# Kernel optimization log

Hardware: AMD Instinct MI355X
Metric: run time of the kernel (lower is better)

The kernel has to match this reference:

```python
"""Hybrid chunk-causal streaming-encoder trunk (DEPTH layers).

Each layer: adaLN-modulated pre-RMSNorm -> one combined input projection whose columns are
partitioned among three parallel head groups (differential attention with ALiBi, multi-head
latent attention with decoupled rotary key, spatial-gating token MLP) -> concatenation over
head groups -> one output projection -> gated residual; then adaLN-modulated pre-RMSNorm ->
gated MLP with a causal depthwise convolution -> gated residual.

Inputs: x (BATCH, SEQ, D_MODEL) f32, c (BATCH, D_MODEL) f32, positions (BATCH, SEQ) int32,
per-layer parameters stacked on a leading DEPTH axis. Output: (BATCH, SEQ, D_MODEL).
"""
import math
import jax, jax.numpy as jnp
from jax import lax
import numpy as np

D_MODEL = 2048
BATCH = 2
SEQ = 8192
DEPTH = 4

CHUNK = 64
Q_BLOCK = 128
EPS = 1e-6

DA_HEADS = 6
DA_QK = 64
DA_V = 128
MLA_HEADS = 6
MLA_Q_RANK = 512
MLA_KV_RANK = 256
MLA_NOPE = 128
MLA_ROPE = 64
MLA_V = 128
ROPE_THETA = 10000.0
SG_GROUPS = 4
SG_CH = 128
SG_LEN = 128
D_FF = 5632
CONV_W = 3

DA_WIDTH = DA_HEADS * DA_V
MLA_WIDTH = MLA_HEADS * MLA_V
SG_WIDTH = SG_GROUPS * SG_CH
D_MIX = DA_WIDTH + MLA_WIDTH + SG_WIDTH

SPLITS = (DA_HEADS * 2 * DA_QK, DA_HEADS * 2 * DA_QK, DA_WIDTH,
          MLA_Q_RANK, MLA_KV_RANK, MLA_ROPE, SG_WIDTH, SG_WIDTH)
IN_COLS = sum(SPLITS)
SPLIT_IDX = tuple(int(i) for i in np.cumsum(SPLITS)[:-1])
ALIBI_SLOPES = tuple(2.0 ** (-8.0 * (h + 1) / DA_HEADS) for h in range(DA_HEADS))


def rms_norm(x, gain=None):
    xf = x.astype(jnp.float32)
    y = xf * lax.rsqrt(jnp.mean(xf * xf, axis=-1, keepdims=True) + EPS)
    if gain is not None:
        y = y * gain.astype(jnp.float32)
    return y.astype(x.dtype)


def rope_cos_sin(pos):
    half = MLA_ROPE // 2
    inv = ROPE_THETA ** (-jnp.arange(half, dtype=jnp.float32) / half)
    ang = pos.astype(jnp.float32)[..., None] * inv
    return jnp.cos(ang)[:, :, None, :], jnp.sin(ang)[:, :, None, :]


def apply_rope(x, cos, sin):
    xf = x.astype(jnp.float32)
    x1, x2 = jnp.split(xf, 2, axis=-1)
    return jnp.concatenate([x1 * cos - x2 * sin, x2 * cos + x1 * sin], axis=-1).astype(x.dtype)


def to_heads(t):
    return t.transpose(0, 2, 1, 3)


def chunk_causal_attention(qs, ks, v, coefs, alibi=None):
    '''out = sum_i coefs[i] * softmax(q_i k_i^T / sqrt(d) + bias) v under the block-causal
    chunk mask (key chunk <= query chunk). qs, ks: tuples of (B,H,S,dk); v: (B,H,S,dv);
    alibi: optional (slopes (H,), positions (B,S)). Queries are swept in Q_BLOCK blocks.'''
    B, H, S, _ = v.shape
    nb = S // Q_BLOCK
    scale = qs[0].shape[-1] ** -0.5
    key_chunk = jnp.arange(S) // CHUNK
    blocks = lambda t: t.reshape(B, H, nb, Q_BLOCK, t.shape[-1]).transpose(2, 0, 1, 3, 4)
    q_blocks = tuple(blocks(q) for q in qs)
    if alibi is not None:
        slopes, pos = alibi
        posf = pos.astype(jnp.float32)
        pos_blocks = posf.reshape(B, nb, Q_BLOCK).transpose(1, 0, 2)
    else:
        pos_blocks = jnp.zeros((nb, B, Q_BLOCK), jnp.float32)

    def step(args):
        qb, pb, ib = args
        q_chunk = (ib * Q_BLOCK + jnp.arange(Q_BLOCK)) // CHUNK
        mask = key_chunk[None, :] <= q_chunk[:, None]
        bias = 0.0
        if alibi is not None:
            dist = jnp.abs(pb[:, :, None] - posf[:, None, :])
            bias = -slopes[None, :, None, None] * dist[:, None]
        probs = 0.0
        for q_i, k_i, c_i in zip(qb, ks, coefs):
            s = jnp.einsum('bhqd,bhkd->bhqk', q_i, k_i).astype(jnp.float32) * scale + bias
            s = jnp.where(mask, s, -jnp.inf)
            probs = probs + c_i * jax.nn.softmax(s, axis=-1)
        return jnp.einsum('bhqk,bhkd->bhqd', probs.astype(v.dtype), v)

    out = lax.map(step, (q_blocks, pos_blocks, jnp.arange(nb)))
    return out.transpose(1, 2, 0, 3, 4).reshape(B, H, S, v.shape[-1])


def diff_attention(q, k, v, pos, slopes, q_gain, k_gain, lq1, lk1, lq2, lk2, head_gain, lam_init):
    B, S, _ = q.shape
    q = rms_norm(q.reshape(B, S, DA_HEADS, 2, DA_QK), q_gain)
    k = rms_norm(k.reshape(B, S, DA_HEADS, 2, DA_QK), k_gain)
    v = v.reshape(B, S, DA_HEADS, DA_V)
    lam = (jnp.exp(jnp.sum(lq1 * lk1)) - jnp.exp(jnp.sum(lq2 * lk2)) + lam_init).astype(jnp.float32)
    o = chunk_causal_attention(
        (to_heads(q[..., 0, :]), to_heads(q[..., 1, :])),
        (to_heads(k[..., 0, :]), to_heads(k[..., 1, :])),
        to_heads(v), (1.0, -lam), alibi=(slopes, pos))
    o = rms_norm(o, head_gain[:, None, :]) * (1.0 - lam_init)
    return o.transpose(0, 2, 1, 3).reshape(B, S, DA_WIDTH)


def latent_attention(q_a, kv_a, k_rope, cos, sin, q_a_gain, w_uq, kv_a_gain, w_ukv, q_gain, k_gain):
    B, S, _ = q_a.shape
    q = (rms_norm(q_a, q_a_gain) @ w_uq).reshape(B, S, MLA_HEADS, MLA_NOPE + MLA_ROPE)
    kv = (rms_norm(kv_a, kv_a_gain) @ w_ukv).reshape(B, S, MLA_HEADS, MLA_NOPE + MLA_V)
    k_nope, v = kv[..., :MLA_NOPE], kv[..., MLA_NOPE:]
    k_r = jnp.broadcast_to(k_rope[:, :, None, :], (B, S, MLA_HEADS, MLA_ROPE))
    k = jnp.concatenate([k_nope, k_r], axis=-1)
    q = rms_norm(q, q_gain)
    k = rms_norm(k, k_gain)
    q = jnp.concatenate([q[..., :MLA_NOPE], apply_rope(q[..., MLA_NOPE:], cos, sin)], axis=-1)
    k = jnp.concatenate([k[..., :MLA_NOPE], apply_rope(k[..., MLA_NOPE:], cos, sin)], axis=-1)
    o = chunk_causal_attention((to_heads(q),), (to_heads(k),), to_heads(v), (1.0,))
    return o.transpose(0, 2, 1, 3).reshape(B, S, MLA_WIDTH)


def spatial_gating(u, v, v_gain, w_s, b_s):
    B, S, _ = u.shape
    u = jax.nn.gelu(u).reshape(B, S, SG_GROUPS, SG_CH)
    v = rms_norm(jax.nn.gelu(v).reshape(B, S, SG_GROUPS, SG_CH), v_gain)
    v = v.reshape(B, S // SG_LEN, SG_LEN, SG_GROUPS, SG_CH)
    w = w_s * jnp.tril(jnp.ones((SG_LEN, SG_LEN), w_s.dtype))
    s = jnp.einsum('gts,bnsgc->bntgc', w, v) + b_s.T[None, None, :, :, None]
    return (u * s.reshape(B, S, SG_GROUPS, SG_CH)).reshape(B, S, SG_WIDTH)


def conv_ffn(h, w_up, conv_w, conv_b, w_down):
    a = h @ w_up
    S = a.shape[1]
    ap = jnp.pad(a, ((0, 0), (CONV_W - 1, 0), (0, 0)))
    y = conv_b + a * conv_w[CONV_W - 1]
    for j in range(CONV_W - 1):
        y = y + ap[:, j:j + S] * conv_w[j]
    g, val = jnp.split(y, 2, axis=-1)
    return (jax.nn.silu(g) * val) @ w_down


def setup_inputs(seed: int = 0) -> dict:
    key = jax.random.key(seed)
    keys = jax.random.split(key, 32)
    counter = [0]

    def nxt():
        k = keys[counter[0]]
        counter[0] += 1
        return k

    def nrm(shape, scale):
        return jax.random.normal(nxt(), shape, jnp.float32) * scale

    def gain(shape):
        return 1.0 + nrm(shape, 0.02)

    L, D = DEPTH, D_MODEL
    x = nrm((BATCH, SEQ, D), 1.0)
    c = nrm((BATCH, D), 1.0)
    offset = jax.random.randint(nxt(), (BATCH, 1), 0, 1024, jnp.int32)
    positions = offset + jnp.arange(SEQ, dtype=jnp.int32)[None, :]
    return {
        'x': x,
        'c': c,
        'positions': positions,
        'w_ada': nrm((L, D, 6 * D), 0.01),
        'b_ada': nrm((L, 6 * D), 0.01),
        'w_in': nrm((L, D, IN_COLS), D ** -0.5),
        'da_q_gain': gain((L, DA_QK)),
        'da_k_gain': gain((L, DA_QK)),
        'da_lq1': nrm((L, DA_QK), 0.1),
        'da_lk1': nrm((L, DA_QK), 0.1),
        'da_lq2': nrm((L, DA_QK), 0.1),
        'da_lk2': nrm((L, DA_QK), 0.1),
        'da_head_gain': gain((L, DA_HEADS, DA_V)),
        'mla_q_a_gain': gain((L, MLA_Q_RANK)),
        'mla_w_uq': nrm((L, MLA_Q_RANK, MLA_HEADS * (MLA_NOPE + MLA_ROPE)), MLA_Q_RANK ** -0.5),
        'mla_kv_a_gain': gain((L, MLA_KV_RANK)),
        'mla_w_ukv': nrm((L, MLA_KV_RANK, MLA_HEADS * (MLA_NOPE + MLA_V)), MLA_KV_RANK ** -0.5),
        'mla_q_gain': gain((L, MLA_NOPE + MLA_ROPE)),
        'mla_k_gain': gain((L, MLA_NOPE + MLA_ROPE)),
        'sg_v_gain': gain((L, SG_GROUPS, SG_CH)),
        'sg_w': nrm((L, SG_GROUPS, SG_LEN, SG_LEN), SG_LEN ** -0.5),
        'sg_b': gain((L, SG_GROUPS, SG_LEN)),
        'w_out': nrm((L, D_MIX, D), D_MIX ** -0.5),
        'ffn_w_up': nrm((L, D, 2 * D_FF), D ** -0.5),
        'ffn_conv_w': nrm((L, CONV_W, 2 * D_FF), CONV_W ** -0.5),
        'ffn_conv_b': nrm((L, 2 * D_FF), 0.01),
        'ffn_w_down': nrm((L, D_FF, D), D_FF ** -0.5),
    }


def reference(x, c, positions, w_ada, b_ada, w_in, da_q_gain, da_k_gain, da_lq1, da_lk1,
              da_lq2, da_lk2, da_head_gain, mla_q_a_gain, mla_w_uq, mla_kv_a_gain, mla_w_ukv,
              mla_q_gain, mla_k_gain, sg_v_gain, sg_w, sg_b, w_out, ffn_w_up, ffn_conv_w,
              ffn_conv_b, ffn_w_down):
    cond = jax.nn.silu(c)
    slopes = jnp.asarray(ALIBI_SLOPES, jnp.float32)
    cos, sin = rope_cos_sin(positions)
    for l in range(DEPTH):
        mod = (cond @ w_ada[l] + b_ada[l])[:, None, :]
        sh1, sc1, g1, sh2, sc2, g2 = jnp.split(mod, 6, axis=-1)
        h = rms_norm(x) * (1.0 + sc1) + sh1
        z = h @ w_in[l]
        da_q, da_k, da_v, q_a, kv_a, k_rope, sg_u, sg_v = jnp.split(z, SPLIT_IDX, axis=-1)
        lam_init = 0.8 - 0.6 * math.exp(-0.3 * l)
        out_a = diff_attention(da_q, da_k, da_v, positions, slopes, da_q_gain[l], da_k_gain[l],
                               da_lq1[l], da_lk1[l], da_lq2[l], da_lk2[l], da_head_gain[l], lam_init)
        out_b = latent_attention(q_a, kv_a, k_rope, cos, sin, mla_q_a_gain[l], mla_w_uq[l],
                                 mla_kv_a_gain[l], mla_w_ukv[l], mla_q_gain[l], mla_k_gain[l])
        out_c = spatial_gating(sg_u, sg_v, sg_v_gain[l], sg_w[l], sg_b[l])
        mix = jnp.concatenate([out_a, out_b, out_c], axis=-1) @ w_out[l]
        x = x + g1 * mix
        h = rms_norm(x) * (1.0 + sc2) + sh2
        x = x + g2 * conv_ffn(h, ffn_w_up[l], ffn_conv_w[l], ffn_conv_b[l], ffn_w_down[l])
    return x
```

## Files before the change

kernel.hip:

```cpp
#include <hip/hip_runtime.h>
#include <cstdio>
#include <cstdint>
#include <cmath>
#define GAS __attribute__((address_space(1)))
#define LAS __attribute__((address_space(3)))
namespace pg8 {
#define PG8_LAS __attribute__((address_space(3)))
typedef unsigned short bf16_t;
typedef short bf16x8 __attribute__((ext_vector_type(8)));
typedef float f32x4 __attribute__((ext_vector_type(4)));
typedef unsigned u32x4 __attribute__((ext_vector_type(4)));
constexpr int BM = 256, BK = 64, HALF = 128, HTB = HALF * BK * 2  , STAGE_BYTES = 8 * HTB, NXCD = 8, WGM = 8;

__host__ __device__ __forceinline__ int lds_byte(int r, int c) { const int st = (r >> 4) * 2 + (c >> 5), rr = r & 15, cc = c & 31, ob = rr * 64 + cc * 2; return st * 1024 + (ob ^ (((ob >> 9) & 1) << 5)); }
__host__ __device__ __forceinline__ void stage_rc(int b, int& R, int& C) { const int st = b / 1024, sb = b % 1024, swz = sb ^ (((sb >> 9) & 1) << 5); R = (st >> 1) * 16 + swz / 64; C = (st & 1) * 32 + (swz % 64) / 2; }
__host__ __device__ __forceinline__ int perm32(int rho) { const int n = rho >> 4, i = rho & 15; return 8 * (i >> 2) + 4 * n + (i & 3); }

struct Unit { int pm, pn; };
struct Gemm { const bf16_t* A; const bf16_t* Bt; int M, N, K; };

struct StaticOrder {
    int nM, nN, nwg, G, c;
    __host__ __device__ void init(int M, int N, int G_, int c_) { nM = M / BM; nN = N / BM; nwg = nM * nN; G = G_; c = c_; }
    __host__ __device__ bool next(int i, Unit& u) const {
// ... 285 lines not shown
#pragma unroll
            for (int m = 0; m < 4; ++m) { float* rowp = C + (size_t)(row0 + ai * HALF + m * 16) * ldc + col0;
#pragma unroll
                for (int bj = 0; bj < 2; ++bj)
#pragma unroll
                    for (int n = 0; n < 2; ++n) *(f32x4*)(rowp + bj * HALF + n * 16) = acc[ai][bj][m][n]; }
    }
};
struct EpiNull {
    static constexpr bool PERM = true, AFTER_DRAIN = false;
    float* C;
    __device__ __forceinline__ void operator()(const f32x4 (&acc)[2][2][4][2], const Unit& u, int wr, int wc, int fr, int fq) const {
        f32x4 s = {0.f, 0.f, 0.f, 0.f};
#pragma unroll
        for (int ai = 0; ai < 2; ++ai)
#pragma unroll
            for (int bj = 0; bj < 2; ++bj)
#pragma unroll
                for (int m = 0; m < 4; ++m)
#pragma unroll
                    for (int n = 0; n < 2; ++n) s += acc[ai][bj][m][n];
        C[(size_t)(u.pm * 44 + u.pn) * 512 + (wr * 4 + wc) * 64 + fq * 16 + fr] = (s[0] + s[1]) + (s[2] + s[3]);
    }
};
struct EpiResid {
    static constexpr bool PERM = false, AFTER_DRAIN = false;
    const float* xin; float* out; int ldc; const float* gate; int gate_stride;
    __device__ __forceinline__ void operator()(const f32x4 (&acc)[2][2][4][2], const Unit& u, int wr, int wc, int fr, int fq) const {
        const int row0 = u.pm * BM + wr * 64 + fr, col0 = u.pn * BM + wc * 32 + 4 * fq;
        const float* gp = gate + (size_t)((u.pm * BM) / SEQ) * gate_stride + col0;
        f32x4 gv[2][2];
#pragma unroll
        for (int bj = 0; bj < 2; ++bj)
#pragma unroll
            for (int n = 0; n < 2; ++n) gv[bj][n] = *(const f32x4*)(gp + bj * HALF + n * 16);
#pragma unroll
        for (int ai = 0; ai < 2; ++ai) {
            f32x4 xv[4][2][2];
#pragma unroll
            for (int m = 0; m < 4; ++m) { const size_t off = (size_t)(row0 + ai * HALF + m * 16) * ldc + col0;
#pragma unroll
                for (int bj = 0; bj < 2; ++bj)
#pragma unroll
                    for (int n = 0; n < 2; ++n) xv[m][bj][n] = *(const f32x4*)(xin + off + bj * HALF + n * 16); }
#pragma unroll
            for (int m = 0; m < 4; ++m) { const size_t off = (size_t)(row0 + ai * HALF + m * 16) * ldc + col0;
#pragma unroll
                for (int bj = 0; bj < 2; ++bj)
#pragma unroll
                    for (int n = 0; n < 2; ++n) *(f32x4*)(out + off + bj * HALF + n * 16) = xv[m][bj][n] + gv[bj][n] * acc[ai][bj][m][n]; }
        }
    }
};
struct EpiBf16S {
    static constexpr bool PERM = true, AFTER_DRAIN = false;
    bf16_t* O; int ldc;
    __device__ __forceinline__ void operator()(const f32x4 (&acc)[2][2][4][2], const Unit& u, int wr, int wc, int fr, int fq) const {
        const int row0 = u.pm * BM + wr * 64 + fr, col0 = u.pn * BM + wc * 32 + 8 * fq;
#pragma unroll
        for (int ai = 0; ai < 2; ++ai)
#pragma unroll
            for (int m = 0; m < 4; ++m) { bf16_t* rowp = O + (size_t)(row0 + ai * HALF + m * 16) * ldc + col0;
#pragma unroll
                for (int bj = 0; bj < 2; ++bj) { const f32x4 v0 = acc[ai][bj][m][0], v1 = acc[ai][bj][m][1]; u32x4 w;
                    w.x = cvt_pk_bf16(v0[0], v0[1]); w.y = cvt_pk_bf16(v0[2], v0[3]); w.z = cvt_pk_bf16(v1[0], v1[1]); w.w = cvt_pk_bf16(v1[2], v1[3]);
                    *(u32x4*)(rowp + bj * HALF) = w; } }
    }
};
template <int CTRL> __device__ __forceinline__ float dppf(float old, float src) { return __builtin_bit_cast(float, __builtin_amdgcn_update_dpp(__builtin_bit_cast(int, old), __builtin_bit_cast(int, src), CTRL, 0xF, 0xF, false)); }
struct EpiConvGate {
    static constexpr bool PERM = true, AFTER_DRAIN = false;
    bf16_t* U; float* EDGE; const float* cw; const float* cb;
    __device__ __forceinline__ void operator()(const f32x4 (&acc)[2][2][4][2], const Unit& u, int wr, int wc, int fr, int fq) const {
        const int ch0 = u.pn * 128 + wc * 32 + 8 * fq, rowb = u.pm * BM + wr * 64;
#pragma unroll
        for (int ai = 0; ai < 2; ++ai) { const int blk = (rowb + ai * HALF) >> 6;
            if (fr < 2) { float* e = EDGE + ((size_t)(blk * 4 + fr) * 2) * DFF + ch0;
#pragma unroll
                for (int bj = 0; bj < 2; ++bj) { *(f32x4*)(e + bj * DFF) = acc[ai][bj][0][0]; *(f32x4*)(e + bj * DFF + 4) = acc[ai][bj][0][1]; } }
            if (fr >= 14) { float* e = EDGE + ((size_t)(blk * 4 + fr - 12) * 2) * DFF + ch0;
#pragma unroll
                for (int bj = 0; bj < 2; ++bj) { *(f32x4*)(e + bj * DFF) = acc[ai][bj][3][0]; *(f32x4*)(e + bj * DFF + 4) = acc[ai][bj][3][1]; } }
        }
#pragma unroll
        for (int n = 0; n < 2; ++n) {
            const int ch = ch0 + 4 * n;
            f32x4 w[2][3], bb[2];
#pragma unroll
            for (int bj = 0; bj < 2; ++bj) { bb[bj] = *(const f32x4*)(cb + bj * DFF + ch);
#pragma unroll
                for (int j = 0; j < 3; ++j) w[bj][j] = *(const f32x4*)(cw + (size_t)j * (2 * DFF) + bj * DFF + ch); }
#pragma unroll
            for (int ai = 0; ai < 2; ++ai)
#pragma unroll
                for (int m = 0; m < 4; ++m) {
                    f32x4 y[2];
#pragma unroll
                    for (int bj = 0; bj < 2; ++bj) { const f32x4 cur = acc[ai][bj][m][n]; const f32x4 prv = m > 0 ? acc[ai][bj][m - 1][n] : (f32x4){0.f, 0.f, 0.f, 0.f};
                        f32x4 s1, s2;
#pragma unroll
                        for (int e = 0; e < 4; ++e) {
                            if (m > 0) { s1[e] = dppf<0x111>(dpp_mov<0x121>(prv[e]), cur[e]); s2[e] = dppf<0x112>(dpp_mov<0x122>(prv[e]), cur[e]); }
                            else { s1[e] = dpp_mov<0x111>(cur[e]); s2[e] = dpp_mov<0x112>(cur[e]); } }
                        y[bj] = bb[bj] + w[bj][2] * cur + w[bj][1] * s1 + w[bj][0] * s2; }
                    const f32x4 tg = y[0] * -1.4426950408889634f;
                    f32x4 ev; ev[0] = __builtin_amdgcn_exp2f(tg[0]); ev[1] = __builtin_amdgcn_exp2f(tg[1]); ev[2] = __builtin_amdgcn_exp2f(tg[2]); ev[3] = __builtin_amdgcn_exp2f(tg[3]);
                    const f32x4 dn = ev + 1.0f;
                    f32x4 rc; rc[0] = __builtin_amdgcn_rcpf(dn[0]); rc[1] = __builtin_amdgcn_rcpf(dn[1]); rc[2] = __builtin_amdgcn_rcpf(dn[2]); rc[3] = __builtin_amdgcn_rcpf(dn[3]);
                    const f32x4 o = (y[0] * rc) * y[1];
                    unsigned long long pk = (unsigned long long)cvt_pk_bf16(o[0], o[1]) | ((unsigned long long)cvt_pk_bf16(o[2], o[3]) << 32);
                    *(unsigned long long*)(U + (size_t)(rowb + ai * HALF + m * 16 + fr) * DFF + ch) = pk;
                }
        }
    }
};
__device__ __forceinline__ float lane_xor16_sum(float v) { auto r = __builtin_amdgcn_permlane16_swap(__float_as_uint(v), __float_as_uint(v), false, false); return __uint_as_float(r[0]) + __uint_as_float(r[1]); }
__device__ __forceinline__ float lane_xor32_sum(float v) { auto r = __builtin_amdgcn_permlane32_swap(__float_as_uint(v), __float_as_uint(v), false, false); return __uint_as_float(r[0]) + __uint_as_float(r[1]); }
__device__ __forceinline__ float sq4(f32x4 v) { return (v[0] * v[0] + v[1] * v[1]) + (v[2] * v[2] + v[3] * v[3]); }
__device__ __forceinline__ u32x4 pk8(f32x4 a, f32x4 b) { u32x4 w; w.x = cvt_pk_bf16(a[0], a[1]); w.y = cvt_pk_bf16(a[2], a[3]); w.z = cvt_pk_bf16(b[0], b[1]); w.w = cvt_pk_bf16(b[2], b[3]); return w; }
__device__ __forceinline__ float gelu_t(float x) { const float u = 0.7978845608028654f * (x + 0.044715f * x * x * x); const float e = __expf(2.0f * u); return 0.5f * x * (2.0f - 2.0f * __builtin_amdgcn_rcpf(e + 1.0f)); }
__device__ __forceinline__ f32x4 gelu4(f32x4 v) { return (f32x4){gelu_t(v[0]), gelu_t(v[1]), gelu_t(v[2]), gelu_t(v[3])}; }
struct EpiInProj {
    static constexpr bool PERM = true, AFTER_DRAIN = false;
    bf16_t *QD, *KD, *VD, *QA, *KVA, *GV; float *UU, *KR, *SSQ_QA, *SSQ_KVA, *SSQ_SGV, *SSQ_KR;
    const float *qg, *kg, *qag, *kvag, *sgvg;
    __device__ __forceinline__ void operator()(const f32x4 (&acc)[2][2][4][2], const Unit& u, int wr, int wc, int fr, int fq) const {
        const int pn = u.pn, rowb = u.pm * BM + wr * 64 + fr, b = (u.pm * BM) / SEQ, c8 = wc * 32 + 8 * fq;
        if (pn < 6) {
            const bool isk = pn >= 3; const int G = 4 * (isk ? pn - 3 : pn) + wc;
            const float* gp = isk ? kg : qg;
            const f32x4 g00 = *(const f32x4*)(gp + 8 * fq), g01 = *(const f32x4*)(gp + 8 * fq + 4), g10 = *(const f32x4*)(gp + 32 + 8 * fq), g11 = *(const f32x4*)(gp + 32 + 8 * fq + 4);
            bf16_t* dst = (isk ? KD : QD) + ((size_t)(b * 12 + G) * SEQ) * 64 + 8 * fq;
            const float post = isk ? 1.0f : QS_DA;
#pragma unroll
            for (int ai = 0; ai < 2; ++ai)
#pragma unroll
                for (int m = 0; m < 4; ++m) { const f32x4 v00 = acc[ai][0][m][0], v01 = acc[ai][0][m][1], v10 = acc[ai][1][m][0], v11 = acc[ai][1][m][1];
                    float ss = (sq4(v00) + sq4(v01)) + (sq4(v10) + sq4(v11)); ss = lane_xor16_sum(ss); ss = lane_xor32_sum(ss);
                    const float r = rsqrtf(ss * (1.f / 64) + EPS) * post;
                    bf16_t* d = dst + (size_t)((rowb + ai * HALF + m * 16) & (SEQ - 1)) * 64;
                    *(u32x4*)d = pk8(v00 * g00 * r, v01 * g01 * r); *(u32x4*)(d + 32) = pk8(v10 * g10 * r, v11 * g11 * r); }
        } else if (pn < 9) {
#pragma unroll
            for (int bj = 0; bj < 2; ++bj) { bf16_t* dst = VD + ((size_t)(b * NH + 2 * (pn - 6) + bj) * SEQ) * 128 + c8;
#pragma unroll
                for (int ai = 0; ai < 2; ++ai)
#pragma unroll
                    for (int m = 0; m < 4; ++m) *(u32x4*)(dst + (size_t)((rowb + ai * HALF + m * 16) & (SEQ - 1)) * 128) = pk8(acc[ai][bj][m][0], acc[ai][bj][m][1]); }
        } else if (pn < 12) {
            const bool iskv = pn == 11; const int ct = iskv ? 0 : 256 * (pn - 9);
            const float* gp = (iskv ? kvag : qag) + ct + c8;
            const f32x4 g00 = *(const f32x4*)gp, g01 = *(const f32x4*)(gp + 4), g10 = *(const f32x4*)(gp + HALF), g11 = *(const f32x4*)(gp + HALF + 4);
            bf16_t* dst = (iskv ? KVA : QA) + ct + c8; const int ld = iskv ? KVRANK : QRANK;
            float* sq = iskv ? SSQ_KVA + wc : SSQ_QA + (pn - 9) * 4 + wc; const int sld = iskv ? 4 : 8;
#pragma unroll
            for (int ai = 0; ai < 2; ++ai)
#pragma unroll
                for (int m = 0; m < 4; ++m) { const int row = rowb + ai * HALF + m * 16;
                    const f32x4 v00 = acc[ai][0][m][0], v01 = acc[ai][0][m][1], v10 = acc[ai][1][m][0], v11 = acc[ai][1][m][1];
                    float ss = (sq4(v00) + sq4(v01)) + (sq4(v10) + sq4(v11)); ss = lane_xor16_sum(ss); ss = lane_xor32_sum(ss);
                    if (fq == 0) sq[(size_t)row * sld] = ss;
                    *(u32x4*)(dst + (size_t)row * ld) = pk8(v00 * g00, v01 * g01); *(u32x4*)(dst + (size_t)row * ld + HALF) = pk8(v10 * g10, v11 * g11); }
        } else if (pn < 14) {
            float* dst = UU + 256 * (pn - 12) + c8;
#pragma unroll
            for (int ai = 0; ai < 2; ++ai)
#pragma unroll
                for (int m = 0; m < 4; ++m) { float* d = dst + (size_t)(rowb + ai * HALF + m * 16) * 512;
#pragma unroll
                    for (int bj = 0; bj < 2; ++bj) { *(f32x4*)(d + bj * HALF) = gelu4(acc[ai][bj][m][0]); *(f32x4*)(d + bj * HALF + 4) = gelu4(acc[ai][bj][m][1]); } }
        } else if (pn < 16) {
            const int g0 = 2 * (pn - 14);
#pragma unroll
            for (int bj = 0; bj < 2; ++bj) { const float* gp = sgvg + (g0 + bj) * 128 + c8; const f32x4 ga = *(const f32x4*)gp, gb = *(const f32x4*)(gp + 4);
                bf16_t* dst = GV + (g0 + bj) * 128 + c8; float* sq = SSQ_SGV + (g0 + bj) * 4 + wc;
#pragma unroll
                for (int ai = 0; ai < 2; ++ai)
#pragma unroll
                    for (int m = 0; m < 4; ++m) { const int row = rowb + ai * HALF + m * 16; const f32x4 a = gelu4(acc[ai][bj][m][0]), c = gelu4(acc[ai][bj][m][1]);
                        float ss = sq4(a) + sq4(c); ss = lane_xor16_sum(ss); ss = lane_xor32_sum(ss);
                        if (fq == 0) sq[(size_t)row * 16] = ss;
                        *(u32x4*)(dst + (size_t)row * 512) = pk8(a * ga, c * gb); } }
        } else {
            if (wc < 2) {
#pragma unroll
                for (int ai = 0; ai < 2; ++ai)
#pragma unroll
                    for (int m = 0; m < 4; ++m) { const int row = rowb + ai * HALF + m * 16; float* d = KR + (size_t)row * 64 + c8; *(f32x4*)d = acc[ai][0][m][0]; *(f32x4*)(d + 4) = acc[ai][0][m][1];
                        float ss = sq4(acc[ai][0][m][0]) + sq4(acc[ai][0][m][1]); ss = lane_xor16_sum(ss); ss = lane_xor32_sum(ss); if (fq == 0) SSQ_KR[(size_t)row * 2 + wc] = ss; } }
        }
    }
};
struct EpiMlaQ {
    static constexpr bool PERM = true, AFTER_DRAIN = false;
    bf16_t* QM; const float *SSQ_QA, *COS, *SIN, *qg; PG8_LAS float* X;
    __device__ __forceinline__ void operator()(const f32x4 (&acc)[2][2][4][2], const Unit& u, int wr, int wc, int fr_, int fq_) const {
// ... 650 lines not shown
    _Pragma("unroll") for (int r = 0; r < 16; ++r) { p0[r] = dl; p1[r] = dl; } \
    if (PIPE_GEN) qkt_pipe<DQK, (b) * SHM_K>(p0, p1, ka, qr); else qkt<DQK, false>(p0, p1, K_lds + (b) * SHM_K, qr, r32, hi); fixup<true>(p0, p1, P_lds + (b) * 64, posq, slope2, false, hi); fr_softmax(p0, p1, l_reg, pa0, pa1, pa2, pa3); FA_SBAR(); \
    pv_d0_pipe(o, vb0 + (b) * SHM_V, pa0, pa1, pa2, pa3); } } while (0)
    FD_SLOAD(T0 * KVBLK); FD_SWRITE(0); FD_SLOAD((T0 + 1) * KVBLK); FD_SWRITE(1); FD_SLOAD((T0 + 2) * KVBLK);
    __syncthreads();
    int j = T0;
    for (; j < NT - 4; j += 2) {
        FD_LIN(0);
        __syncthreads();
        FD_SWRITE(0); FD_SLOAD((j + 3) * KVBLK);
        FD_LIN(1);
        __syncthreads();
        FD_SWRITE(1); FD_SLOAD((j + 4) * KVBLK);
    }
    for (; j < NT; j += 2) {
        FD_GEN(0, j);
        __syncthreads();
        if (j + 2 < NT) { FD_SWRITE(0); FD_SLOAD((j + 3) * KVBLK); }
        FD_GEN(1, j + 1);
        __syncthreads();
        if (j + 2 < NT) { FD_SWRITE(1); }
    }
    { auto rr = __builtin_amdgcn_permlane32_swap(__float_as_uint(l_reg), __float_as_uint(l_reg), false, false); l_reg = __uint_as_float(rr[0]) + __uint_as_float(rr[1]); }
    l_out = l_reg;
#undef FD_SLOAD
#undef FD_SWRITE
#undef FD_LIN
#undef FD_GEN
}

__device__ __forceinline__ void attn_pass_da5p(const bf16* __restrict__ Qb, const bf16* __restrict__ Kh, const bf16* __restrict__ Vh, const int* __restrict__ posb, float slope2, int cw, int q0, int T0, int NT,
                                               LAS unsigned char* lds, int tid_, f32x16 (&o)[4], float& l_out) {
    typedef Lds<64> L; constexpr int DQK = 64, SHM_K = L::SHM_K, B_OFF = L::END;
    const int wid = __builtin_amdgcn_readfirstlane(tid_ >> 6); int lane; asm volatile("v_mbcnt_lo_u32_b32 %0, -1, 0\n\tv_mbcnt_hi_u32_b32 %0, -1, %0" : "=v"(lane));
    const int tid = wid * 64 + lane, r32 = lane & 31, hi = lane >> 5;
    if (wid >= 4) __builtin_amdgcn_s_setprio(1);
    LAS unsigned char* V_lds = lds + L::V_OFF; LAS unsigned char* K_lds = lds + L::K_OFF; LAS float* P_lds = (LAS float*)(lds + L::POS_OFF); LAS float* B_lds = (LAS float*)(lds + B_OFF);
    float l_reg = 0.f;
#pragma unroll
    for (int d = 0; d < 4; ++d) o[d] = f32x16{};
    bf16x8 qr[4];
    { const bf16* Qw = Qb + (size_t)(wid * QBLK) * DQK; unsigned qgo = (unsigned)(r32 * DQK + hi * 8) * 2u; asm volatile("" : "+v"(qgo));
#pragma unroll
      for (int d0 = 0; d0 < 4; ++d0) qr[d0] = ldg<bf16x8>(Qw + d0 * 16, qgo); }
    const float posq = (float)posb[q0 + wid * QBLK + r32];
    const float dl = slope2 * (posq - (float)cw);
    const int tmax = NT - 4 + (wid >> 1);
    const int sr = tid >> 4, sc = (tid & 15) * 8, vst0 = v_st_nat(sr, sc), vst1 = v_st_nat(32 + sr, sc);
    const int kr = tid >> 3, kc = (tid & 7) * 8, kst = kswz(kr, kc * 2);
    unsigned vgo = (unsigned)(sr * DV + sc) * 2u, kgo = (unsigned)(kr * DQK + kc) * 2u, pgo = (unsigned)(tid & 63) * 4u; asm volatile("" : "+v"(vgo), "+v"(kgo), "+v"(pgo));
    const int vb0 = (int)(uintptr_t)V_lds + v_rd_base(lane);
    int ka[4]; k_bases(ka, K_lds, r32, hi);
    bf16x8 vs0, vs1, ks0; int ps;
#define FP_LOADV(t) do { unsigned kk_ = (unsigned)__builtin_amdgcn_readfirstlane((int)((t) * KVBLK)); asm volatile("" : "+s"(kk_)); const bf16* Vt_ = Vh + (size_t)kk_ * DV; \
    vs0 = ldg<bf16x8>(Vt_, vgo); vs1 = ldg<bf16x8>(Vt_ + 32 * DV, vgo); } while (0)
#define FP_LOADK(t) do { unsigned kk_ = (unsigned)__builtin_amdgcn_readfirstlane((int)((t) * KVBLK)); asm volatile("" : "+s"(kk_)); ks0 = ldg<bf16x8>(Kh + (size_t)kk_ * DQK, kgo); ps = ldg<int>(posb + kk_, pgo); } while (0)
#define FP_WRITEV(b) do { *(LAS bf16x8*)(V_lds + (b) * SHM_V + vst0) = vs0; *(LAS bf16x8*)(V_lds + (b) * SHM_V + vst1) = vs1; } while (0)
#define FP_WRITEK(b) do { *(LAS bf16x8*)(K_lds + (b) * SHM_K + kst) = ks0; B_lds[(b) * 512 + tid] = slope2 * (float)(ps - cw); if (tid < 64) P_lds[(b) * 64 + tid] = (float)ps; } while (0)
#define FP_BINIT(x0, x1, b) do { const LAS float* bl_ = B_lds + (b) * 512 + wid * 64 + 4 * hi; \
    _Pragma("unroll") for (int g = 0; g < 4; ++g) { const f32x4 k0 = *(const LAS f32x4*)(bl_ + 8 * g), k1 = *(const LAS f32x4*)(bl_ + 32 + 8 * g); \
        _Pragma("unroll") for (int e = 0; e < 4; ++e) { x0[4 * g + e] = k0[e]; x1[4 * g + e] = k1[e]; } } } while (0)
#define FP_QK(x0, x1, t, b) do { if ((t) < NT - 4) { FP_BINIT(x0, x1, b); qkt<DQK, false>(x0, x1, K_lds + (b) * SHM_K, qr, r32, hi); } \
    else { _Pragma("unroll") for (int r = 0; r < 16; ++r) { x0[r] = dl; x1[r] = dl; } qkt<DQK, false>(x0, x1, K_lds + (b) * SHM_K, qr, r32, hi); fixup<true>(x0, x1, P_lds + (b) * 64, posq, slope2, false, hi); } } while (0)
    f32x16 c0, c1;
    {
        FP_LOADV(T0); FP_LOADK(T0);
        bf16x8 vB0, vB1, kB; int pB;
        { unsigned kk_ = (unsigned)__builtin_amdgcn_readfirstlane((int)((T0 + 1) * KVBLK)); asm volatile("" : "+s"(kk_)); const bf16* Vt_ = Vh + (size_t)kk_ * DV;
          vB0 = ldg<bf16x8>(Vt_, vgo); vB1 = ldg<bf16x8>(Vt_ + 32 * DV, vgo); kB = ldg<bf16x8>(Kh + (size_t)kk_ * DQK, kgo); pB = ldg<int>(posb + kk_, pgo); }
        FP_WRITEV(0); FP_WRITEK(0);
        *(LAS bf16x8*)(V_lds + SHM_V + vst0) = vB0; *(LAS bf16x8*)(V_lds + SHM_V + vst1) = vB1; *(LAS bf16x8*)(K_lds + SHM_K + kst) = kB;
        B_lds[512 + tid] = slope2 * (float)(pB - cw); if (tid < 64) P_lds[64 + tid] = (float)pB;
        FP_LOADK(T0 + 2); FP_LOADV(T0 + 2);
        __syncthreads();
        FP_QK(c0, c1, T0, 0);
        __syncthreads();
        FP_WRITEK(0); FP_LOADK(T0 + 3);
    }
    int s = T0;
    for (; s <= NT - 6; ++s) {
        const int b = s & 1, nb = b ^ 1, kof = nb * SHM_K;
        f32x16 n0, n1; bf16x8 pa0, pa1, pa2, pa3;
        FP_BINIT(n0, n1, nb);
        bf16x8 a0 = k_read<0>(ka[0] + kof), b0 = k_read<4096>(ka[0] + kof), a1 = k_read<0>(ka[1] + kof), b1 = k_read<4096>(ka[1] + kof);
        float sa = 0.f, sb = 0.f;
#define FP_SM(d) do { _Pragma("unroll") for (int r = 4 * (d); r < 4 * (d) + 4; ++r) { c0[r] = __builtin_amdgcn_exp2f(c0[r]); c1[r] = __builtin_amdgcn_exp2f(c1[r]); sa += c0[r]; sb += c1[r]; } } while (0)
        FA_LGK(2); FA_SBAR(); n0 = __builtin_amdgcn_mfma_f32_32x32x16_bf16(a0, qr[0], n0, 0, 0, 0); n1 = __builtin_amdgcn_mfma_f32_32x32x16_bf16(b0, qr[0], n1, 0, 0, 0); FP_SM(0); FA_SBAR();
        a0 = k_read<0>(ka[2] + kof); b0 = k_read<4096>(ka[2] + kof);
        FA_LGK(2); FA_SBAR(); n0 = __builtin_amdgcn_mfma_f32_32x32x16_bf16(a1, qr[1], n0, 0, 0, 0); n1 = __builtin_amdgcn_mfma_f32_32x32x16_bf16(b1, qr[1], n1, 0, 0, 0); FP_SM(1); FA_SBAR();
        a1 = k_read<0>(ka[3] + kof); b1 = k_read<4096>(ka[3] + kof);
        FA_LGK(2); FA_SBAR(); n0 = __builtin_amdgcn_mfma_f32_32x32x16_bf16(a0, qr[2], n0, 0, 0, 0); n1 = __builtin_amdgcn_mfma_f32_32x32x16_bf16(b0, qr[2], n1, 0, 0, 0); FP_SM(2); FA_SBAR();
        FA_LGK(0); FA_SBAR(); n0 = __builtin_amdgcn_mfma_f32_32x32x16_bf16(a1, qr[3], n0, 0, 0, 0); n1 = __builtin_amdgcn_mfma_f32_32x32x16_bf16(b1, qr[3], n1, 0, 0, 0); FP_SM(3); FA_SBAR();
#undef FP_SM
        l_reg += sa + sb;
        typedef unsigned u32x4_t __attribute__((ext_vector_type(4)));
#define FA_PKS(P, BASE, OUT) do { u32x4_t w = {cvtpk(P[BASE + 0], P[BASE + 1]), cvtpk(P[BASE + 2], P[BASE + 3]), cvtpk(P[BASE + 4], P[BASE + 5]), cvtpk(P[BASE + 6], P[BASE + 7])}; OUT = __builtin_bit_cast(bf16x8, w); } while (0)
        FA_PKS(c0, 0, pa0); FA_PKS(c0, 8, pa1); FA_PKS(c1, 0, pa2); FA_PKS(c1, 8, pa3);
#undef FA_PKS
        FA_SBAR();
        if (s > T0) { FP_WRITEV(nb); FP_WRITEK(b); FP_LOADV(s + 2); FP_LOADK(s + 3); }
        FA_SBAR();
        pv_d0_pipe(o, vb0 + b * SHM_V, pa0, pa1, pa2, pa3);
        __syncthreads();
        c0 = n0; c1 = n1;
    }
    if (s > T0) { const int b = (s - 1) & 1; FP_WRITEV(b); FP_WRITEK(b ^ 1); FP_LOADV(s + 2); FP_LOADK(s + 3); }
    for (; s < NT; ++s) {
        const int b = s & 1, nb = b ^ 1;
        f32x16 n0 = f32x16{}, n1 = f32x16{};
        if (s + 1 < NT && s + 1 <= tmax) FP_QK(n0, n1, s + 1, nb);
        if (s <= tmax) { bf16x8 pa0, pa1, pa2, pa3; fr_softmax(c0, c1, l_reg, pa0, pa1, pa2, pa3); FA_SBAR(); pv_d0_pipe(o, vb0 + b * SHM_V, pa0, pa1, pa2, pa3); }
        __syncthreads();
        if (s + 2 < NT) FP_WRITEV(b);
        if (s + 3 < NT) { FP_WRITEK(nb); FP_LOADV(s + 3); }
        if (s + 4 < NT) FP_LOADK(s + 4);
        c0 = n0; c1 = n1;
    }
    { auto rr = __builtin_amdgcn_permlane32_swap(__float_as_uint(l_reg), __float_as_uint(l_reg), false, false); l_reg = __uint_as_float(rr[0]) + __uint_as_float(rr[1]); }
    __builtin_amdgcn_s_setprio(0);
    l_out = l_reg;
#undef FP_LOADV
#undef FP_LOADK
#undef FP_WRITEV
#undef FP_WRITEK
#undef FP_BINIT
#undef FP_QK
}
}

constexpr int CW_BAR = 4096;
constexpr int CW_Q = 8192;
__device__ __forceinline__ int next_unit(Frame& F, unsigned* ctr) {
    LAS unsigned* uq = (LAS unsigned*)(F.lds + LDSCTL_OFF + 16);
    __syncthreads();
    if (F.tid == 0) *uq = atomicAdd(ctr, 1u);
    __syncthreads();
    return __builtin_amdgcn_readfirstlane((int)*uq);
}
template <int MODE = 0> __device__ __forceinline__ void ph_attn_da(Frame& F, int l, int rep = 0) {
    const bf16 *QD = WSP(bf16, WS_QD), *KD = WSP(bf16, WS_KD), *VD = WSP(bf16, WS_VD);
    bf16* MIX = rep == 2 ? WSP(bf16, WS_U) : WSP(bf16, WS_MIX); float* O1 = WSP(float, WS_O1);
    const int lane = F.lane;
    LAS float* al = (LAS float*)(F.lds + fa::Lds<64>::WS_OFF) + F.wave * 64;
    const float s1 = wave_sum(FIN(I_LQ1)[l * 64 + lane] * FIN(I_LK1)[l * 64 + lane]);
    const float s2 = wave_sum(FIN(I_LQ2)[l * 64 + lane] * FIN(I_LK2)[l * 64 + lane]);
    const float lam_init = __int_as_float(__builtin_amdgcn_readfirstlane(__float_as_int(LAM_INIT[l])));
    const float lam = __int_as_float(__builtin_amdgcn_readfirstlane(__float_as_int(expf(s1) - expf(s2) + lam_init)));
    float gqm = fabsf(FIN(I_DAQG)[l * 64 + lane]), gkm = fabsf(FIN(I_DAKG)[l * 64 + lane]);
    gqm = wave_max(gqm); gkm = wave_max(gkm);
    const float bound = __int_as_float(__builtin_amdgcn_readfirstlane(__float_as_int(1.01f * 11.5416f * gqm * gkm)));
    const float reach = __int_as_float(__builtin_amdgcn_readfirstlane(__float_as_int(2.0f * bound + 160.0f)));
    if ((MODE == 5) != (bound < 40.0f)) return;
    const int* posmm = WSP(int, WS_POSMM);
    unsigned* ctr = (unsigned*)(F.ws + WS_CTL) + (rep == 2 ? 20000 + 64 * (l * 2) : CW_Q + 64 * 8 * (l * 4 + 0 + rep));
    for (;;) {
        const int u = next_unit(F, ctr); if (u >= 384) break;
        const int qb = 31 - u / 12, bh = u % 12, b = bh / NH, h = bh % NH, q0 = qb * 256, NT = q0 / 64 + 4;
        const int* posb = F.pos + b * SEQ;
        const float slope2 = __int_as_float(__builtin_amdgcn_readfirstlane(__float_as_int(ALIBI_SLOPE[h] * LOG2E)));
        const size_t orow = (size_t)(b * SEQ + q0 + F.wave * 32);
        int T0 = 0, TL = 0; bool lin = false;
        { const int* qm = posmm + (size_t)(b * 128 + qb * 4) * 2; int qmin = qm[0], qmax = qm[1];
#pragma unroll
          for (int c = 1; c < 4; ++c) { qmin = qm[2 * c] < qmin ? qm[2 * c] : qmin; qmax = qm[2 * c + 1] > qmax ? qm[2 * c + 1] : qmax; }
          const int* km = posmm + (size_t)(b * 128) * 2;
          for (; T0 < NT - 4; ++T0) { const int kmin = km[2 * T0], kmax = km[2 * T0 + 1]; int dmin = qmin - kmax; if (kmin - qmax > dmin) dmin = kmin - qmax; if (dmin < 0) dmin = 0;
              if (!(slope2 * (float)dmin > reach)) break; }
          T0 &= ~1;
          for (TL = T0; TL < NT; ++TL) if (km[2 * TL + 1] > qmin) break;
          if (TL < NT - 4) TL = T0;
          int span = qm[1] - qm[0];
#pragma unroll
          for (int c = 1; c < 4; ++c) { const int sp = qm[2 * c + 1] - qm[2 * c]; span = sp > span ? sp : span; }
          lin = TL >= NT - 4 && slope2 * (float)span <= 24.0f;
        }
        for (int mp = 0; mp < 2; ++mp) {
            f32x16 o[4]; float l1;
            const bf16* Qp = QD + ((size_t)(bh * 2 + mp) * SEQ + q0) * 64; const int bhk = rep == 2 ? 0 : bh; const bf16* Kp = KD + (size_t)(bhk * 2 + mp) * SEQ * 64; const bf16* Vp = VD + (size_t)bhk * SEQ * 128;
            if (MODE == 5 && lin) { const int cw = posmm[(size_t)(b * 128 + qb * 4 + (__builtin_amdgcn_readfirstlane(F.tid >> 6) >> 1)) * 2];
                fa::attn_pass_da5p(Qp, Kp, Vp, posb, slope2, cw, q0, T0, NT, F.lds, F.tid, o, l1); }
            else fa::attn_pass<64, true, 1, MODE>(Qp, Kp, Vp, posb, slope2, bound, TL, q0, T0, NT, F.lds, F.tid, o, l1);
            int le_; asm volatile("v_mbcnt_lo_u32_b32 %0, -1, 0\n\tv_mbcnt_hi_u32_b32 %0, -1, %0" : "=v"(le_)); const int r32 = le_ & 31, hi = le_ >> 5;
            float f[16];
            if (mp == 0) {
                fa::row_bcast(1.0f / l1, al, r32, hi, f);
                float* ob = O1 + orow * 768 + h * 128; unsigned lo = (unsigned)(4 * hi * 768 + r32) * 4u; asm volatile("" : "+v"(lo));
#pragma unroll
                for (int r2 = 0; r2 < 16; ++r2)
#pragma unroll
// ... 303 lines not shown
```

Measured before the change: 8.849 ms.

## Hoist all K LDS reads, move V/K staging after barrier, widen conv-gate stores

In the attention main loop, all eight K fragment LDS reads are issued up front with graded lgkmcnt waits, replacing the interleaved reload pattern. The global-to-LDS staging of V and K for future tiles now happens after the end-of-iteration barrier instead of before the PV step, which changes the prefetch distance and removes one scheduling barrier plus the post-loop cleanup. Separately, the conv-gate GEMM epilogue processes both channel halves together and emits one 16-byte store per row instead of two 8-byte stores. The changes raise register pressure and alter buffer-index timing, so correctness of the double-buffer indexing is a risk.

```diff
diff --git a/kernel.hip b/kernel.hip
--- a/kernel.hip
+++ b/kernel.hip
@@ -391,18 +391,20 @@
 #pragma unroll
                 for (int bj = 0; bj < 2; ++bj) { *(f32x4*)(e + bj * DFF) = acc[ai][bj][3][0]; *(f32x4*)(e + bj * DFF + 4) = acc[ai][bj][3][1]; } }
         }
-#pragma unroll
-        for (int n = 0; n < 2; ++n) {
-            const int ch = ch0 + 4 * n;
-            f32x4 w[2][3], bb[2];
-#pragma unroll
-            for (int bj = 0; bj < 2; ++bj) { bb[bj] = *(const f32x4*)(cb + bj * DFF + ch);
-#pragma unroll
-                for (int j = 0; j < 3; ++j) w[bj][j] = *(const f32x4*)(cw + (size_t)j * (2 * DFF) + bj * DFF + ch); }
-#pragma unroll
-            for (int ai = 0; ai < 2; ++ai)
-#pragma unroll
-                for (int m = 0; m < 4; ++m) {
+        f32x4 w[2][2][3], bb[2][2];
+#pragma unroll
+        for (int n = 0; n < 2; ++n)
+#pragma unroll
+            for (int bj = 0; bj < 2; ++bj) { bb[n][bj] = *(const f32x4*)(cb + bj * DFF + ch0 + 4 * n);
+#pragma unroll
+                for (int j = 0; j < 3; ++j) w[n][bj][j] = *(const f32x4*)(cw + (size_t)j * (2 * DFF) + bj * DFF + ch0 + 4 * n); }
+#pragma unroll
+        for (int ai = 0; ai < 2; ++ai)
+#pragma unroll
+            for (int m = 0; m < 4; ++m) {
+                unsigned pkw[4];
+#pragma unroll
+                for (int n = 0; n < 2; ++n) {
                     f32x4 y[2];
 #pragma unroll
                     for (int bj = 0; bj < 2; ++bj) { const f32x4 cur = acc[ai][bj][m][n]; const f32x4 prv = m > 0 ? acc[ai][bj][m - 1][n] : (f32x4){0.f, 0.f, 0.f, 0.f};
@@ -411,16 +413,17 @@
                         for (int e = 0; e < 4; ++e) {
                             if (m > 0) { s1[e] = dppf<0x111>(dpp_mov<0x121>(prv[e]), cur[e]); s2[e] = dppf<0x112>(dpp_mov<0x122>(prv[e]), cur[e]); }
                             else { s1[e] = dpp_mov<0x111>(cur[e]); s2[e] = dpp_mov<0x112>(cur[e]); } }
-                        y[bj] = bb[bj] + w[bj][2] * cur + w[bj][1] * s1 + w[bj][0] * s2; }
+                        y[bj] = bb[n][bj] + w[n][bj][2] * cur + w[n][bj][1] * s1 + w[n][bj][0] * s2; }
                     const f32x4 tg = y[0] * -1.4426950408889634f;
                     f32x4 ev; ev[0] = __builtin_amdgcn_exp2f(tg[0]); ev[1] = __builtin_amdgcn_exp2f(tg[1]); ev[2] = __builtin_amdgcn_exp2f(tg[2]); ev[3] = __builtin_amdgcn_exp2f(tg[3]);
                     const f32x4 dn = ev + 1.0f;
                     f32x4 rc; rc[0] = __builtin_amdgcn_rcpf(dn[0]); rc[1] = __builtin_amdgcn_rcpf(dn[1]); rc[2] = __builtin_amdgcn_rcpf(dn[2]); rc[3] = __builtin_amdgcn_rcpf(dn[3]);
                     const f32x4 o = (y[0] * rc) * y[1];
-                    unsigned long long pk = (unsigned long long)cvt_pk_bf16(o[0], o[1]) | ((unsigned long long)cvt_pk_bf16(o[2], o[3]) << 32);
-                    *(unsigned long long*)(U + (size_t)(rowb + ai * HALF + m * 16 + fr) * DFF + ch) = pk;
+                    pkw[2 * n] = cvt_pk_bf16(o[0], o[1]); pkw[2 * n + 1] = cvt_pk_bf16(o[2], o[3]);
                 }
-        }
+                u32x4 pk; pk.x = pkw[0]; pk.y = pkw[1]; pk.z = pkw[2]; pk.w = pkw[3];
+                *(u32x4*)(U + (size_t)(rowb + ai * HALF + m * 16 + fr) * DFF + ch0) = pk;
+            }
     }
 };
 __device__ __forceinline__ float lane_xor16_sum(float v) { auto r = __builtin_amdgcn_permlane16_swap(__float_as_uint(v), __float_as_uint(v), false, false); return __uint_as_float(r[0]) + __uint_as_float(r[1]); }
@@ -1237,15 +1240,14 @@
         const int b = s & 1, nb = b ^ 1, kof = nb * SHM_K;
         f32x16 n0, n1; bf16x8 pa0, pa1, pa2, pa3;
         FP_BINIT(n0, n1, nb);
-        bf16x8 a0 = k_read<0>(ka[0] + kof), b0 = k_read<4096>(ka[0] + kof), a1 = k_read<0>(ka[1] + kof), b1 = k_read<4096>(ka[1] + kof);
+        const bf16x8 a0 = k_read<0>(ka[0] + kof), b0 = k_read<4096>(ka[0] + kof), a1 = k_read<0>(ka[1] + kof), b1 = k_read<4096>(ka[1] + kof);
+        const bf16x8 a2 = k_read<0>(ka[2] + kof), b2 = k_read<4096>(ka[2] + kof), a3 = k_read<0>(ka[3] + kof), b3 = k_read<4096>(ka[3] + kof);
         float sa = 0.f, sb = 0.f;
 #define FP_SM(d) do { _Pragma("unroll") for (int r = 4 * (d); r < 4 * (d) + 4; ++r) { c0[r] = __builtin_amdgcn_exp2f(c0[r]); c1[r] = __builtin_amdgcn_exp2f(c1[r]); sa += c0[r]; sb += c1[r]; } } while (0)
-        FA_LGK(2); FA_SBAR(); n0 = __builtin_amdgcn_mfma_f32_32x32x16_bf16(a0, qr[0], n0, 0, 0, 0); n1 = __builtin_amdgcn_mfma_f32_32x32x16_bf16(b0, qr[0], n1, 0, 0, 0); FP_SM(0); FA_SBAR();
-        a0 = k_read<0>(ka[2] + kof); b0 = k_read<4096>(ka[2] + kof);
-        FA_LGK(2); FA_SBAR(); n0 = __builtin_amdgcn_mfma_f32_32x32x16_bf16(a1, qr[1], n0, 0, 0, 0); n1 = __builtin_amdgcn_mfma_f32_32x32x16_bf16(b1, qr[1], n1, 0, 0, 0); FP_SM(1); FA_SBAR();
-        a1 = k_read<0>(ka[3] + kof); b1 = k_read<4096>(ka[3] + kof);
-        FA_LGK(2); FA_SBAR(); n0 = __builtin_amdgcn_mfma_f32_32x32x16_bf16(a0, qr[2], n0, 0, 0, 0); n1 = __builtin_amdgcn_mfma_f32_32x32x16_bf16(b0, qr[2], n1, 0, 0, 0); FP_SM(2); FA_SBAR();
-        FA_LGK(0); FA_SBAR(); n0 = __builtin_amdgcn_mfma_f32_32x32x16_bf16(a1, qr[3], n0, 0, 0, 0); n1 = __builtin_amdgcn_mfma_f32_32x32x16_bf16(b1, qr[3], n1, 0, 0, 0); FP_SM(3); FA_SBAR();
+        FA_LGK(6); FA_SBAR(); n0 = __builtin_amdgcn_mfma_f32_32x32x16_bf16(a0, qr[0], n0, 0, 0, 0); n1 = __builtin_amdgcn_mfma_f32_32x32x16_bf16(b0, qr[0], n1, 0, 0, 0); FP_SM(0); FA_SBAR();
+        FA_LGK(4); FA_SBAR(); n0 = __builtin_amdgcn_mfma_f32_32x32x16_bf16(a1, qr[1], n0, 0, 0, 0); n1 = __builtin_amdgcn_mfma_f32_32x32x16_bf16(b1, qr[1], n1, 0, 0, 0); FP_SM(1); FA_SBAR();
+        FA_LGK(2); FA_SBAR(); n0 = __builtin_amdgcn_mfma_f32_32x32x16_bf16(a2, qr[2], n0, 0, 0, 0); n1 = __builtin_amdgcn_mfma_f32_32x32x16_bf16(b2, qr[2], n1, 0, 0, 0); FP_SM(2); FA_SBAR();
+        FA_LGK(0); FA_SBAR(); n0 = __builtin_amdgcn_mfma_f32_32x32x16_bf16(a3, qr[3], n0, 0, 0, 0); n1 = __builtin_amdgcn_mfma_f32_32x32x16_bf16(b3, qr[3], n1, 0, 0, 0); FP_SM(3); FA_SBAR();
 #undef FP_SM
         l_reg += sa + sb;
         typedef unsigned u32x4_t __attribute__((ext_vector_type(4)));
@@ -1253,13 +1255,11 @@
         FA_PKS(c0, 0, pa0); FA_PKS(c0, 8, pa1); FA_PKS(c1, 0, pa2); FA_PKS(c1, 8, pa3);
 #undef FA_PKS
         FA_SBAR();
-        if (s > T0) { FP_WRITEV(nb); FP_WRITEK(b); FP_LOADV(s + 2); FP_LOADK(s + 3); }
-        FA_SBAR();
         pv_d0_pipe(o, vb0 + b * SHM_V, pa0, pa1, pa2, pa3);
         __syncthreads();
+        FP_WRITEV(b); FP_WRITEK(nb); FP_LOADV(s + 3); FP_LOADK(s + 4);
         c0 = n0; c1 = n1;
     }
-    if (s > T0) { const int b = (s - 1) & 1; FP_WRITEV(b); FP_WRITEK(b ^ 1); FP_LOADV(s + 2); FP_LOADK(s + 3); }
     for (; s < NT; ++s) {
         const int b = s & 1, nb = b ^ 1;
         f32x16 n0 = f32x16{}, n1 = f32x16{};
```

New measurement: 8.776 ms (median of 2 runs). About the same (-0.8%).
